# Optimization experiments

Hardware: AMD Instinct MI355X
Metric: run time of the kernel (lower is better)

Reference implementation:

```python
"""Hybrid bidirectional encoder trunk: DEPTH layers, each with parallel head groups
(differential softmax attention with T5 relative bias | bidirectional chunked GLA |
bidirectional chunkwise retention) behind ONE combined input projection and ONE output
projection, followed by a gated MLP with a centred depthwise convolution; final RMSNorm.

Inputs:  x (BATCH, SEQ, D_MODEL) float32 plus per-layer parameters (see setup_inputs).
Output:  (BATCH, SEQ, D_MODEL).
"""
import math
import jax, jax.numpy as jnp
from jax import lax
import numpy as np

D_MODEL = 2048
BATCH = 2
SEQ = 4096
DEPTH = 4

HEAD_V = 128
N_HEADS_TOTAL = D_MODEL // HEAD_V
DIFF_HEADS = N_HEADS_TOTAL // 2
GLA_HEADS = N_HEADS_TOTAL // 4
RET_HEADS = N_HEADS_TOTAL - DIFF_HEADS - GLA_HEADS
DIFF_QK = HEAD_V // 2
GLA_DK = HEAD_V // 2
GLA_DV = HEAD_V
GLA_GATE_RANK = 16
GLA_TAU = 16.0
GLA_CHUNK = 32
RET_DK = HEAD_V // 2
RET_DV = HEAD_V
RET_CHUNK = 64
ROPE_BASE = 10000.0
N_BUCKETS = 32
MAX_DISTANCE = 128
Q_BLOCK = 128
D_FF = ((8 * D_MODEL // 3 + 255) // 256) * 256
CONV_W = 3
EPS = 1e-6

DIFF_W = DIFF_HEADS * HEAD_V
GLA_W = GLA_HEADS * GLA_DV
RET_W = RET_HEADS * RET_DV
MIX_W = DIFF_W + GLA_W + RET_W
IN_SPLITS = (DIFF_HEADS * 2 * DIFF_QK, DIFF_HEADS * 2 * DIFF_QK, DIFF_W,
             GLA_HEADS * GLA_DK, GLA_HEADS * GLA_DK, GLA_W, GLA_W, GLA_GATE_RANK, GLA_GATE_RANK,
             RET_HEADS * RET_DK, RET_HEADS * RET_DK, RET_W, RET_W)
IN_W = sum(IN_SPLITS)


F32 = jnp.float32


def rmsnorm(x, g):
    xf = x.astype(F32)
    y = xf * lax.rsqrt(jnp.mean(xf * xf, axis=-1, keepdims=True) + EPS)
    return (y * g.astype(F32)).astype(x.dtype)


def split_heads(t, n):
    b, s, _ = t.shape
    return t.reshape(b, s, n, -1).transpose(0, 2, 1, 3)


def head_rmsnorm(o, g):
    of = o.astype(F32)
    of = of * lax.rsqrt(jnp.mean(of * of, axis=-1, keepdims=True) + EPS)
    b, h, t, d = o.shape
    return (of.transpose(0, 2, 1, 3).reshape(b, t, h * d) * g.astype(F32)).astype(o.dtype)


def t5_bucket(rel):
    half = N_BUCKETS // 2
    max_exact = half // 2
    ret = jnp.where(rel > 0, half, 0)
    n = jnp.abs(rel)
    nf = jnp.maximum(n, 1).astype(F32)
    large = max_exact + (jnp.log(nf / max_exact) / math.log(MAX_DISTANCE / max_exact)
                         * (half - max_exact)).astype(jnp.int32)
    large = jnp.minimum(large, half - 1)
    return ret + jnp.where(n < max_exact, n, large)


def rotary(t, positions):
    half = t.shape[-1] // 2
    inv = 1.0 / (ROPE_BASE ** jnp.linspace(0.0, 1.0, half, dtype=F32))
    ang = positions.astype(F32)[:, None] * inv[None, :]
    cos, sin = jnp.cos(ang), jnp.sin(ang)
    t1, t2 = t[..., :half].astype(F32), t[..., half:].astype(F32)
    return jnp.concatenate([t1 * cos - t2 * sin, t1 * sin + t2 * cos], axis=-1).astype(t.dtype)


def diff_attention(q, k, v, lam, bias_rel):
    b, h, t, _ = q.shape
    nb = t // Q_BLOCK
    scale = DIFF_QK ** -0.5
    k1, k2 = k[..., :DIFF_QK], k[..., DIFF_QK:]
    q_blocks = q.reshape(b, h, nb, Q_BLOCK, -1).transpose(2, 0, 1, 3, 4)
    starts = jnp.arange(nb, dtype=jnp.int32) * Q_BLOCK
    key_pos = jnp.arange(t, dtype=jnp.int32)

    def block(args):
        qb, s = args
        q_pos = s + jnp.arange(Q_BLOCK, dtype=jnp.int32)
        bias = bias_rel[:, key_pos[None, :] - q_pos[:, None] + t - 1]
        s1 = jnp.einsum('bhqd,bhkd->bhqk', qb[..., :DIFF_QK], k1).astype(F32) * scale + bias
        s2 = jnp.einsum('bhqd,bhkd->bhqk', qb[..., DIFF_QK:], k2).astype(F32) * scale + bias
        p = jax.nn.softmax(s1, axis=-1) - lam * jax.nn.softmax(s2, axis=-1)
        return jnp.einsum('bhqk,bhkd->bhqd', p.astype(v.dtype), v)

    out = lax.map(block, (q_blocks, starts))
    return out.transpose(1, 2, 0, 3, 4).reshape(b, h, t, -1)


def chunk_states(k_end, v, chunk_decay):
    kv = jnp.einsum('bhnck,bhncv->nbhkv', k_end, v)
    dec = jnp.moveaxis(chunk_decay, 2, 0)[..., None]

    def step(state, inp):
        kv_n, d_n = inp
        return d_n * state + kv_n, state

    init = jnp.zeros(kv.shape[1:], kv.dtype)
    _, prev = lax.scan(step, init, (kv, dec))
    return jnp.moveaxis(prev, 0, 2)


def gla_direction(q, k, v, log_a):
    b, h, t, dk = q.shape
    dv = v.shape[-1]
    c = GLA_CHUNK
    n = t // c
    q, k = q.reshape(b, h, n, c, dk), k.reshape(b, h, n, c, dk)
    v = v.reshape(b, h, n, c, dv)
    cum = jnp.cumsum(log_a.astype(F32).reshape(b, h, n, c, dk), axis=3)
    last = cum[..., -1:, :]
    lower = jnp.tril(jnp.ones((c, c), dtype=bool))
    pair = jnp.where(lower[:, :, None],
                     jnp.exp(jnp.minimum(cum[..., :, None, :] - cum[..., None, :, :], 0.0)), 0.0)
    scores = jnp.einsum('bhnik,bhnjk,bhnijk->bhnij', q, k, pair.astype(q.dtype))
    intra = jnp.einsum('bhnij,bhnjv->bhniv', scores, v)
    states = chunk_states(k * jnp.exp(last - cum).astype(k.dtype), v,
                          jnp.exp(last[..., 0, :]).astype(k.dtype))
    inter = jnp.einsum('bhnik,bhnkv->bhniv', q * jnp.exp(cum).astype(q.dtype), states)
    return (intra + inter).reshape(b, h, t, dv)


def retention_direction(q, k, v, log_gamma):
    b, h, t, dk = q.shape
    dv = v.shape[-1]
    c = RET_CHUNK
    n = t // c
    q, k = q.reshape(b, h, n, c, dk), k.reshape(b, h, n, c, dk)
    v = v.reshape(b, h, n, c, dv)
    pos = jnp.arange(c, dtype=F32)
    rel = pos[:, None] - pos[None, :]
    lg = log_gamma.astype(F32)
    decay = jnp.where(rel >= 0, jnp.exp(lg[:, None, None] * jnp.maximum(rel, 0.0)), 0.0)
    scores = jnp.einsum('bhnid,bhnjd->bhnij', q, k) * decay[None, :, None].astype(q.dtype)
    intra = jnp.einsum('bhnij,bhnjv->bhniv', scores, v)
    xi = jnp.exp(lg[:, None] * (pos + 1.0))
    zeta = jnp.exp(lg[:, None] * (c - 1.0 - pos))
    chunk_dec = jnp.broadcast_to(jnp.exp(lg * c)[None, :, None, None], (b, h, n, dk))
    states = chunk_states(k * zeta[None, :, None, :, None].astype(k.dtype), v, chunk_dec.astype(k.dtype))
    inter = jnp.einsum('bhnid,bhndv->bhniv', q, states) * xi[None, :, None, :, None].astype(q.dtype)
    return (intra + inter).reshape(b, h, t, dv)


def flip_t(z):
    return jnp.flip(z, axis=2)


def hybrid_mixer(h, w_in, lam_params, lam_init, bias_rel, gate_w, gate_b,
                 decay_logit, head_gain, w_o):
    t = h.shape[1]
    proj = h @ w_in
    split_idx = [int(i) for i in np.cumsum(IN_SPLITS)[:-1]]
    (dq, dk, dv, gq, gk, gv, gr, ga_f, ga_b, rq, rk, rv, rg) = jnp.split(proj, split_idx, axis=-1)
    g_diff = head_gain[:DIFF_W]
    g_gla = head_gain[DIFF_W:DIFF_W + GLA_W]
    g_ret = head_gain[DIFF_W + GLA_W:]

    lp = lam_params.astype(F32)
    lam = jnp.exp(jnp.sum(lp[0] * lp[1])) - jnp.exp(jnp.sum(lp[2] * lp[3])) + lam_init
    a_out = diff_attention(split_heads(dq, DIFF_HEADS), split_heads(dk, DIFF_HEADS),
                           split_heads(dv, DIFF_HEADS), lam, bias_rel)
    a_out = head_rmsnorm(a_out, g_diff) * (1.0 - lam_init)

    q = split_heads(gq, GLA_HEADS) * (GLA_DK ** -0.5)
    k = split_heads(gk, GLA_HEADS)
    v = split_heads(gv, GLA_HEADS)
    la_f = split_heads(jax.nn.log_sigmoid((ga_f @ gate_w[0] + gate_b[0]).astype(F32)) / GLA_TAU, GLA_HEADS)
    la_b = split_heads(jax.nn.log_sigmoid((ga_b @ gate_w[1] + gate_b[1]).astype(F32)) / GLA_TAU, GLA_HEADS)
    o = gla_direction(q, k, v, la_f) + flip_t(gla_direction(flip_t(q), flip_t(k), flip_t(v), flip_t(la_b)))
    b_out = head_rmsnorm(o, g_gla) * jax.nn.silu(gr)

    pos = jnp.arange(t, dtype=jnp.int32)
    q = rotary(split_heads(rq, RET_HEADS), pos)
    k = rotary(split_heads(rk, RET_HEADS), pos) * (RET_DK ** -0.5)
    v = split_heads(rv, RET_HEADS)
    log_gamma = jax.nn.log_sigmoid(decay_logit.astype(F32))
    o = retention_direction(q, k, v, log_gamma[0]) + flip_t(
        retention_direction(flip_t(q), flip_t(k), flip_t(v), log_gamma[1]))
    c_out = head_rmsnorm(o, g_ret) * jax.nn.silu(rg)

    merged = jnp.concatenate([a_out, b_out, c_out], axis=-1).astype(h.dtype)
    return merged @ w_o


def conv_ffn(h, w_up, conv_w, conv_b, w_down):
    t = h.shape[1]
    u = h @ w_up
    pad = CONV_W // 2
    up = jnp.pad(u, ((0, 0), (pad, pad), (0, 0)))
    u = sum(up[:, i:i + t] * conv_w[i] for i in range(CONV_W)) + conv_b
    a, g = jnp.split(u, 2, axis=-1)
    return (a * jax.nn.silu(g)) @ w_down


def setup_inputs(seed: int = 0) -> dict:
    key = jax.random.key(seed)
    ks = jax.random.split(key, 16)
    nrm = jax.random.normal
    base_logit = jnp.log(2.0 ** (5.0 + jnp.arange(RET_HEADS, dtype=F32)) - 1.0)
    return {
        'x': nrm(ks[0], (BATCH, SEQ, D_MODEL), F32),
        'ln1_g': 1.0 + 0.02 * nrm(ks[1], (DEPTH, D_MODEL), F32),
        'w_in': nrm(ks[2], (DEPTH, D_MODEL, IN_W), F32) * D_MODEL ** -0.5,
        'diff_lambda': 0.1 * nrm(ks[3], (DEPTH, 4, DIFF_QK), F32),
        'rel_bias': 0.5 * nrm(ks[4], (N_BUCKETS, DIFF_HEADS), F32),
        'gla_gate_w': nrm(ks[5], (DEPTH, 2, GLA_GATE_RANK, GLA_HEADS * GLA_DK), F32) * GLA_GATE_RANK ** -0.5,
        'gla_gate_b': 0.1 * nrm(ks[6], (DEPTH, 2, GLA_HEADS * GLA_DK), F32),
        'ret_decay_logit': base_logit + 0.05 * nrm(ks[7], (DEPTH, 2, RET_HEADS), F32),
        'head_gain': 1.0 + 0.02 * nrm(ks[8], (DEPTH, MIX_W), F32),
        'w_o': nrm(ks[9], (DEPTH, MIX_W, D_MODEL), F32) * MIX_W ** -0.5,
        'ln2_g': 1.0 + 0.02 * nrm(ks[10], (DEPTH, D_MODEL), F32),
        'w_up': nrm(ks[11], (DEPTH, D_MODEL, 2 * D_FF), F32) * D_MODEL ** -0.5,
        'conv_w': nrm(ks[12], (DEPTH, CONV_W, 2 * D_FF), F32) * CONV_W ** -0.5,
        'conv_b': 0.02 * nrm(ks[13], (DEPTH, 2 * D_FF), F32),
        'w_down': nrm(ks[14], (DEPTH, D_FF, D_MODEL), F32) * D_FF ** -0.5,
        'final_g': 1.0 + 0.02 * nrm(ks[15], (D_MODEL,), F32),
    }


def reference(x, ln1_g, w_in, diff_lambda, rel_bias, gla_gate_w, gla_gate_b, ret_decay_logit,
              head_gain, w_o, ln2_g, w_up, conv_w, conv_b, w_down, final_g):
    t = x.shape[1]
    rel = jnp.arange(-(t - 1), t, dtype=jnp.int32)
    bias_rel = rel_bias.astype(F32)[t5_bucket(rel)].T
    for layer in range(DEPTH):
        lam_init = 0.8 - 0.6 * math.exp(-0.3 * layer)
        h = rmsnorm(x, ln1_g[layer])
        x = x + hybrid_mixer(h, w_in[layer], diff_lambda[layer], lam_init, bias_rel,
                             gla_gate_w[layer], gla_gate_b[layer], ret_decay_logit[layer],
                             head_gain[layer], w_o[layer])
        h = rmsnorm(x, ln2_g[layer])
        x = x + conv_ffn(h, w_up[layer], conv_w[layer], conv_b[layer], w_down[layer])
    return rmsnorm(x, final_g)
```

## Files before the change

### kernel.hip

```cpp
#include <hip/hip_runtime.h>
#include <hip/hip_cooperative_groups.h>
#include <cstdio>
#include <cstdint>
namespace cg = cooperative_groups;

#ifndef MK_MULTI
#define MK_MULTI 0
#endif

#ifndef PROBE_SUB
#define PROBE_SUB -1
#endif
#define LAS __attribute__((address_space(3)))
typedef unsigned short bf16_t;
typedef short bf16x8 __attribute__((ext_vector_type(8)));
typedef short s16x4 __attribute__((ext_vector_type(4)));
typedef float f32x2 __attribute__((ext_vector_type(2)));
typedef float f32x4 __attribute__((ext_vector_type(4)));
typedef float f32x16 __attribute__((ext_vector_type(16)));
typedef unsigned u32x2 __attribute__((ext_vector_type(2)));
typedef unsigned u32x4 __attribute__((ext_vector_type(4)));

constexpr int NB = 2, T = 4096, M = NB * T, D = 2048, INW = 6176, INP = 6400, DFF = 5632, UPW = 2 * DFF, DEPTH = 4;
constexpr int OQ = 0, OKK = 1024, OV = 2048, GQ = 3072, GK = 3328, GV = 3584, GR = 4096, RQ = 4608, RK = 4864, RV = 5120, RG = 5632, GAF = 6144, GAB = 6160, NGEMM_IN = 6144;
constexpr int SRC_GA = 4608, SRC_RK = 4896, SRC_RV = 5152;
constexpr float EPS = 1e-6f;
constexpr int NTHR = 512, NWAVE = 8;
constexpr int BTAB_N = 448, BTAB_OFF = 224;

constexpr size_t MiB = 1u << 20;
constexpr size_t WS_SS = 0;
constexpr size_t SS_BYTES = 1 * MiB;
constexpr size_t WS_BAR = 768 * 1024;
constexpr size_t WS_LAM = 1 * MiB;
constexpr size_t WS_BTAB = 1 * MiB + 4096;
constexpr size_t WS_ROPE = 2 * MiB;
constexpr size_t WS_W = 3 * MiB;
constexpr size_t W_IN = 0, W_O = 25 * MiB, W_UP = 33 * MiB, W_DN = 77 * MiB, W_LAYER = 99 * MiB;
constexpr size_t WS_XB = WS_W + 4 * W_LAYER;
constexpr size_t WS_PROJ = WS_XB + 32 * MiB;
constexpr size_t WS_MRG = WS_PROJ + 100 * MiB;
constexpr size_t WS_U = WS_MRG + 32 * MiB;
constexpr size_t WS_ACT = WS_U + 176 * MiB;
constexpr size_t WS_KVT = WS_ACT + 88 * MiB;
constexpr size_t WS_ST = WS_KVT + 64 * MiB;
constexpr size_t WS_DEC = WS_ST + 32 * MiB;
constexpr size_t WS_O1 = WS_DEC + 1 * MiB;
constexpr size_t WS_END = WS_O1 + 32 * MiB;

constexpr int LDS_BYTES = 131072 + 256 + 11 * 1024 + 512 * 16 + 4096;

__device__ __forceinline__ unsigned cvt_pk_bf16(float lo, float hi) { unsigned r; asm volatile("v_cvt_pk_bf16_f32 %0, %1, %2" : "=v"(r) : "v"(lo), "v"(hi)); return r; }
__device__ __forceinline__ unsigned f2bf(float f) { unsigned u = __builtin_bit_cast(unsigned, f); return (u + 0x7fffu + ((u >> 16) & 1u)) >> 16; }
__device__ __forceinline__ float bf2f(unsigned short h) { return __builtin_bit_cast(float, (unsigned)h << 16); }
__device__ __forceinline__ float bflo(unsigned w) { return __builtin_bit_cast(float, w << 16); }
__device__ __forceinline__ float bfhi(unsigned w) { return __builtin_bit_cast(float, w & 0xffff0000u); }
__device__ __forceinline__ float logsigmoidf(float x) { return fminf(x, 0.f) - __logf(1.f + __expf(-fabsf(x))); }
__device__ __forceinline__ float siluf(float x) { return x * __builtin_amdgcn_rcpf(1.f + __expf(-x)); }
__device__ __forceinline__ float wave_sum(float v) {
#pragma unroll
    for (int o = 1; o < 64; o <<= 1) v += __shfl_xor(v, o);
    return v;
}
#define LDS_WAIT() asm volatile("s_waitcnt lgkmcnt(0)" ::: "memory")
typedef unsigned long long u64_t;
constexpr float SS_FX = 16777216.0f, SS_IFX = 1.0f / 16777216.0f;
__device__ __forceinline__ float ss_rstd(const u64_t* ss, int row) { return __builtin_amdgcn_rsqf((float)ss[row] * (SS_IFX / (float)2048) + 1e-6f); }
__device__ __forceinline__ int otid() { int t = threadIdx.x; asm volatile("" : "+v"(t)); return t; }

namespace pg8 {
constexpr int BM = 256, BK = 64, HALF = 128, HTB = HALF * BK * 2, STAGE_BYTES = 8 * HTB, NXCD = 8, WGM = 4;
__host__ __device__ __forceinline__ int lds_byte(int r, int c) { const int st = (r >> 4) * 2 + (c >> 5), rr = r & 15, cc = c & 31, ob = rr * 64 + cc * 2; return st * 1024 + (ob ^ (((ob >> 9) & 1) << 5)); }
__host__ __device__ __forceinline__ void stage_rc(int b, int& R, int& C) { const int st = b / 1024, sb = b % 1024, swz = sb ^ (((sb >> 9) & 1) << 5); R = (st >> 1) * 16 + swz / 64; C = (st & 1) * 32 + (swz % 64) / 2; }
__host__ __device__ __forceinline__ int perm32(int rho) { const int n = rho >> 4, i = rho & 15; return 8 * (i >> 2) + 4 * n + (i & 3); }
struct Unit { int pm, pn; };
struct Gemm { const bf16_t* A; const bf16_t* Bt; int M, N, K; };
struct StaticOrder {
    int nM, nN, nwg, G, c;
    __host__ __device__ void init(int M_, int N_, int G_, int c_) { nM = M_ / BM; nN = N_ / BM; nwg = nM * nN; G = G_; c = c_; }
    __host__ __device__ bool next(int i, Unit& u) const {
        const long L = (long)i * G + c; if (L >= nwg) return false;
        int wgid = (int)L; { const int q = nwg / NXCD, r = nwg % NXCD, xcd = wgid % NXCD, off = wgid / NXCD; wgid = (xcd < r ? xcd * (q + 1) : r * (q + 1) + (xcd - r) * q) + off; }
        const int nig = WGM * nN, gid = wgid / nig, fm = gid * WGM, gsz = (nM - fm) < WGM ? (nM - fm) : WGM;
        u.pm = fm + ((wgid % nig) % gsz); u.pn = (wgid % nig) / gsz; return true;
    }
    __device__ __forceinline__ void a_ready(const Unit&) const {}
    __device__ __forceinline__ void done(const Unit&) const {}
};

struct EpiScaleBf16 {
    static constexpr bool PERM = true, AFTER_DRAIN = false;
    bf16_t* O; int ldc; const u64_t* ss;
    __device__ __forceinline__ void operator()(const f32x4 (&acc)[2][2][4][2], const Unit& u, int wr, int wc, int fr, int fq) const {
        const int row0 = u.pm * BM + wr * 64 + fr, col0 = u.pn * BM + wc * 32 + 8 * fq;
#pragma unroll
        for (int ai = 0; ai < 2; ++ai)
#pragma unroll
            for (int m = 0; m < 4; ++m) {
                const int row = row0 + ai * HALF + m * 16;
                const float sc = ss_rstd(ss, row);
                bf16_t* rowp = O + (size_t)row * ldc + col0;
#pragma unroll
                for (int bj = 0; bj < 2; ++bj) { const f32x4 v0 = acc[ai][bj][m][0] * sc, v1 = acc[ai][bj][m][1] * sc;
                    u32x4 w; w.x = cvt_pk_bf16(v0[0], v0[1]); w.y = cvt_pk_bf16(v0[2], v0[3]); w.z = cvt_pk_bf16(v1[0], v1[1]); w.w = cvt_pk_bf16(v1[2], v1[3]);
                    *(u32x4*)(rowp + bj * HALF) = w; }
                asm volatile("" ::: "memory");
            }
    }
};

#define DPPF(old, src, ctrl) __builtin_bit_cast(float, __builtin_amdgcn_update_dpp(__builtin_bit_cast(int, (float)(old)), __builtin_bit_cast(int, (float)(src)), (ctrl), 0xf, 0xf, false))
__device__ __forceinline__ f32x4 dpp4_shr1(f32x4 o, f32x4 v) { return (f32x4){DPPF(o[0], v[0], 0x111), DPPF(o[1], v[1], 0x111), DPPF(o[2], v[2], 0x111), DPPF(o[3], v[3], 0x111)}; }
__device__ __forceinline__ f32x4 dpp4_shl1(f32x4 o, f32x4 v) { return (f32x4){DPPF(o[0], v[0], 0x101), DPPF(o[1], v[1], 0x101), DPPF(o[2], v[2], 0x101), DPPF(o[3], v[3], 0x101)}; }
__device__ __forceinline__ f32x4 dpp4_ror1(f32x4 v) { return (f32x4){DPPF(v[0], v[0], 0x121), DPPF(v[1], v[1], 0x121), DPPF(v[2], v[2], 0x121), DPPF(v[3], v[3], 0x121)}; }
__device__ __forceinline__ f32x4 dpp4_ror15(f32x4 v) { return (f32x4){DPPF(v[0], v[0], 0x12f), DPPF(v[1], v[1], 0x12f), DPPF(v[2], v[2], 0x12f), DPPF(v[3], v[3], 0x12f)}; }
struct EpiConvGate {
    static constexpr bool PERM = true, AFTER_DRAIN = false;
    bf16_t* ACT; const u64_t* ss; const float* cw; const float* cb; float* HB; LAS float* HL;
    __device__ __forceinline__ void operator()(f32x4 (&acc)[2][2][4][2], const Unit& u, int wr, int wc, int fr_in, int fq_in) const {
        int fr = fr_in, fq = fq_in; asm volatile("" : "+v"(fr), "+v"(fq));
        const int wv = wr * 4 + wc;
        LAS float* PAL = HL + 9 * 256; LAS float* DMP = HL + 11 * 256 + (wv * 64 + fq * 16 + fr) * 4; LAS float* WL = HL + 11 * 256 + 512 * 4;
        if (wv < 4) { const int cl = wv * 64 + fq * 16 + fr, ch = ((cl >> 7) ? DFF : 0) + u.pn * 128 + (cl & 127);
            WL[cl] = cw[ch]; WL[256 + cl] = cw[UPW + ch]; WL[512 + cl] = cw[2 * UPW + ch]; WL[768 + cl] = cb[ch]; }
#pragma unroll
        for (int ai = 0; ai < 2; ++ai)
#pragma unroll
            for (int m = 0; m < 4; ++m) { asm volatile("" : "+v"(fr)); const float sc = ss_rstd(ss, u.pm * BM + ai * HALF + wr * 64 + m * 16 + fr);
#pragma unroll
                for (int bj = 0; bj < 2; ++bj)
#pragma unroll
                    for (int n = 0; n < 2; ++n) acc[ai][bj][m][n] *= sc; }
        float* hb = HB + (size_t)(u.pm * (UPW / 256) + u.pn) * 1024;
#pragma unroll
        for (int ai = 0; ai < 2; ++ai) { const int blk = 2 * ai + wr;
            asm volatile("" : "+v"(fr), "+v"(fq)); const int lc0 = wc * 32 + 8 * fq;
#pragma unroll
            for (int bj = 0; bj < 2; ++bj)
#pragma unroll
                for (int n = 0; n < 2; ++n) {
                    LAS float* d0 = fr == 0 ? HL + (blk * 2 + 0) * 256 + bj * 128 + lc0 + 4 * n : DMP;
                    LAS float* d1 = fr == 15 ? HL + (blk * 2 + 1) * 256 + bj * 128 + lc0 + 4 * n : DMP;
                    *(LAS f32x4*)d0 = acc[ai][bj][0][n]; *(LAS f32x4*)d1 = acc[ai][bj][3][n]; }
        }
        asm volatile("s_waitcnt lgkmcnt(0)" ::: "memory"); __builtin_amdgcn_s_barrier(); asm volatile("" ::: "memory");
        if (wv == 0) { const int l4 = (fq * 16 + fr) * 4;
            *(f32x4*)(hb + l4) = *(const LAS f32x4*)(HL + l4); *(f32x4*)(hb + 256 + l4) = *(const LAS f32x4*)(HL + 7 * 256 + l4); }
#pragma unroll
        for (int ai = 0; ai < 2; ++ai) { const int blk = 2 * ai + wr;
            const int upslot = blk > 0 ? (blk - 1) * 2 + 1 : 8, dnslot = blk < 3 ? (blk + 1) * 2 : 8;
#pragma unroll
            for (int q = 0; q < 4; ++q) { const int bj = q >> 1, n = q & 1;
                asm volatile("" : "+v"(fr), "+v"(fq)); const int lc0 = wc * 32 + 8 * fq;
                const int cl = bj * 128 + lc0 + 4 * n;
                const f32x4 w0 = *(const LAS f32x4*)(WL + cl), w1 = *(const LAS f32x4*)(WL + 256 + cl), w2 = *(const LAS f32x4*)(WL + 512 + cl), bb = *(const LAS f32x4*)(WL + 768 + cl);
                f32x4 carry = *(const LAS f32x4*)(HL + upslot * 256 + bj * 128 + lc0 + 4 * n);
                const f32x4 hdn = *(const LAS f32x4*)(HL + dnslot * 256 + bj * 128 + lc0 + 4 * n);
#pragma unroll
                for (int m = 0; m < 4; ++m) { const f32x4 cur = acc[ai][bj][m][n];
                    const f32x4 up = dpp4_shr1(carry, cur);
                    const f32x4 nf = m < 3 ? dpp4_ror15(acc[ai][bj][m < 3 ? m + 1 : 3][n]) : hdn;
                    const f32x4 dn = dpp4_shl1(nf, cur);
                    carry = dpp4_ror1(cur);
                    acc[ai][bj][m][n] = w0 * up + w1 * cur + w2 * dn + bb; }
                if (ai == 0) { LAS float* d0 = ((wr == 0) & (fr == 0)) ? PAL + bj * 128 + lc0 + 4 * n : DMP; *(LAS f32x4*)d0 = acc[ai][bj][0][n]; }
                if (ai == 1) { LAS float* d1 = ((wr == 1) & (fr == 15)) ? PAL + 256 + bj * 128 + lc0 + 4 * n : DMP; *(LAS f32x4*)d1 = acc[ai][bj][3][n]; }
// ... 523 lines not shown
            *(unsigned*)(st + idx * 8192 + v * 64 + k2) = cvt_pk_bf16(s0, s1);
            s0 = d.x * s0 + kv.x; s1 = d.y * s1 + kv.y; }
    }
}

__device__ __forceinline__ void r3_item(const Args& a, int L, int item, LAS unsigned char* lds) {
    const int tid = otid(), wid = tid >> 6, lane = tid & 63, r32 = lane & 31, hi = lane >> 5;
    const int b = item >> 9, hl = (item >> 6) & 7, c = item & 63; const long R0 = (long)b * T + c * 64;
    const bf16_t* proj = (const bf16_t*)(a.ws + WS_PROJ);
    __syncthreads();
    build_cum(a, L, hl, R0, proj, lds);
    LAS float* cum = (LAS float*)(lds + L_CUM);
    LAS bf16_t* VT = (LAS bf16_t*)(lds + L_VT); LAS bf16_t* QK = (LAS bf16_t*)(lds + L_QK);
    LAS bf16_t* P = (LAS bf16_t*)(lds + L_P);
    { const int mat = tid >> 8, i = (tid >> 2) & 63, g = tid & 3;
        const int col = mat == 0 ? (hl < 4 ? GQ + hl * 64 : RQ + (hl - 4) * 64) : (hl < 4 ? GK + hl * 64 : RK + (hl - 4) * 64);
        float va[8], vb[8]; load_qk16(a, proj + (R0 + i) * LD + col, hl, c * 64 + i, g, va, vb);
        const float sg = mat == 0 ? 1.f : -1.f;
#pragma unroll
        for (int dir = 0; dir < 2; ++dir) { float ta[8], tb[8];
#pragma unroll
            for (int e = 0; e < 8; ++e) { ta[e] = va[e] * __expf(sg * cum[(dir * 64 + i) * 64 + g * 8 + e]); tb[e] = vb[e] * __expf(sg * cum[(dir * 64 + i) * 64 + 32 + g * 8 + e]); }
            LAS bf16_t* dst = QK + ((dir * 2 + mat) * 64 + i) * PT;
            *(LAS u32x4*)(dst + g * 8) = pack8(ta); *(LAS u32x4*)(dst + 32 + g * 8) = pack8(tb); } }
    { const int j = tid >> 3, vg = tid & 7; const int vcol = hl < 4 ? GV + hl * 128 : RV + (hl - 4) * 128;
        const bf16_t* vp = proj + (R0 + j) * LD + vcol + vg * 16;
#pragma unroll
        for (int q = 0; q < 2; ++q) { const u32x4 w = *(const u32x4*)(vp + q * 8); const int v0 = vg * 16 + q * 8;
            VT[(v0 + 0) * PT + j] = (bf16_t)(w.x & 0xffff); VT[(v0 + 1) * PT + j] = (bf16_t)(w.x >> 16); VT[(v0 + 2) * PT + j] = (bf16_t)(w.y & 0xffff); VT[(v0 + 3) * PT + j] = (bf16_t)(w.y >> 16);
            VT[(v0 + 4) * PT + j] = (bf16_t)(w.z & 0xffff); VT[(v0 + 5) * PT + j] = (bf16_t)(w.z >> 16); VT[(v0 + 6) * PT + j] = (bf16_t)(w.w & 0xffff); VT[(v0 + 7) * PT + j] = (bf16_t)(w.w >> 16); } }
    __syncthreads();
    { const int dir = wid >> 2, it = (wid >> 1) & 1, jt = wid & 1; f32x16 sc = f32x16{};
        const LAS bf16_t* Qt = QK + ((dir * 2 + 0) * 64) * PT; const LAS bf16_t* Kt = QK + ((dir * 2 + 1) * 64) * PT;
#pragma unroll
        for (int ks = 0; ks < 4; ++ks) { const bf16x8 av = *(const LAS bf16x8*)(Kt + (jt * 32 + r32) * PT + ks * 16 + hi * 8), bv = *(const LAS bf16x8*)(Qt + (it * 32 + r32) * PT + ks * 16 + hi * 8);
            sc = __builtin_amdgcn_mfma_f32_32x32x16_bf16(av, bv, sc, 0, 0, 0); }
        const int i = it * 32 + r32;
#pragma unroll
        for (int g4 = 0; g4 < 4; ++g4) { float v[4];
#pragma unroll
            for (int e = 0; e < 4; ++e) { const int j = jt * 32 + 8 * g4 + 4 * hi + e; const bool keep = dir == 0 ? (j <= i) : (j >= i); v[e] = keep ? sc[g4 * 4 + e] : 0.f; }
            u32x2 w; w.x = cvt_pk_bf16(v[0], v[1]); w.y = cvt_pk_bf16(v[2], v[3]);
            *(LAS u32x2*)(P + (dir * 64 + i) * PT + jt * 32 + 8 * g4 + 4 * hi) = w; } }
    __syncthreads();
    { const int it = wid >> 2, vt = wid & 3; f32x16 acc = f32x16{};
        bf16x8 stf[2][4];
#pragma unroll
        for (int dir = 0; dir < 2; ++dir) { const bf16_t* stp = (const bf16_t*)(a.ws + WS_ST) + (size_t)seqidx(b, hl, dir, c) * 8192 + (vt * 32 + r32) * 64 + hi * 8;
#pragma unroll
            for (int ks = 0; ks < 4; ++ks) stf[dir][ks] = *(const bf16x8*)(stp + ks * 16); }
#pragma unroll
        for (int dir = 0; dir < 2; ++dir) { const LAS bf16_t* Qt = QK + ((dir * 2 + 0) * 64) * PT;
#pragma unroll
            for (int ks = 0; ks < 4; ++ks) { const bf16x8 av = *(const LAS bf16x8*)(P + (dir * 64 + it * 32 + r32) * PT + ks * 16 + hi * 8), bv = *(const LAS bf16x8*)(VT + (vt * 32 + r32) * PT + ks * 16 + hi * 8);
                acc = __builtin_amdgcn_mfma_f32_32x32x16_bf16(av, bv, acc, 0, 0, 0); }
#pragma unroll
            for (int ks = 0; ks < 4; ++ks) { const bf16x8 av = *(const LAS bf16x8*)(Qt + (it * 32 + r32) * PT + ks * 16 + hi * 8), bv = stf[dir][ks];
                acc = __builtin_amdgcn_mfma_f32_32x32x16_bf16(av, bv, acc, 0, 0, 0); } }
        __syncthreads();
        LAS float* OL = (LAS float*)(lds + L_OL);
#pragma unroll
        for (int r = 0; r < 16; ++r) OL[(it * 32 + crow(r, hi)) * OLP + vt * 32 + r32] = acc[r]; }
    __syncthreads();
    { const int row = tid >> 3, seg = tid & 7; const LAS float* op = (const LAS float*)(lds + L_OL) + row * OLP + seg * 16; float ov[16]; float s = 0.f;
#pragma unroll
        for (int e = 0; e < 16; ++e) { ov[e] = op[e]; s += ov[e] * ov[e]; }
        s += __shfl_xor(s, 1); s += __shfl_xor(s, 2); s += __shfl_xor(s, 4);
        const float rs = rsqrtf(s * (1.0f / 128.0f) + EPS);
        const int gcol = (hl < 4 ? GR + hl * 128 : RG + (hl - 4) * 128) + seg * 16;
        const bf16_t* gp = proj + (R0 + row) * LD + gcol; const u32x4 g0 = *(const u32x4*)gp, g1 = *(const u32x4*)(gp + 8);
        float gt[16] = {bflo(g0.x), bfhi(g0.x), bflo(g0.y), bfhi(g0.y), bflo(g0.z), bfhi(g0.z), bflo(g0.w), bfhi(g0.w), bflo(g1.x), bfhi(g1.x), bflo(g1.y), bfhi(g1.y), bflo(g1.z), bfhi(g1.z), bflo(g1.w), bfhi(g1.w)};
        const float* hg = a.head_gain + (size_t)L * D + 1024 + hl * 128 + seg * 16;
        float res[16];
#pragma unroll
        for (int e = 0; e < 16; ++e) res[e] = ov[e] * rs * hg[e] * siluf(gt[e]);
        bf16_t* mp = (bf16_t*)(a.ws + WS_MRG) + (R0 + row) * D + 1024 + hl * 128 + seg * 16;
        u32x4 w0, w1; w0.x = cvt_pk_bf16(res[0], res[1]); w0.y = cvt_pk_bf16(res[2], res[3]); w0.z = cvt_pk_bf16(res[4], res[5]); w0.w = cvt_pk_bf16(res[6], res[7]);
        w1.x = cvt_pk_bf16(res[8], res[9]); w1.y = cvt_pk_bf16(res[10], res[11]); w1.z = cvt_pk_bf16(res[12], res[13]); w1.w = cvt_pk_bf16(res[14], res[15]);
        *(u32x4*)mp = w0; *(u32x4*)(mp + 8) = w1; }
}
}

__device__ __forceinline__ void unpack8(const u32x4 w, float (&v)[8]) { v[0] = bflo(w.x); v[1] = bfhi(w.x); v[2] = bflo(w.y); v[3] = bfhi(w.y); v[4] = bflo(w.z); v[5] = bfhi(w.z); v[6] = bflo(w.w); v[7] = bfhi(w.w); }
__device__ __forceinline__ void conv_fix_panel(const Args& a, int L, int pm) {
    const float* HB = (const float*)(a.ws + WS_U); bf16_t* act = (bf16_t*)(a.ws + WS_ACT);
    const float* cw = a.conv_w + (size_t)L * 3 * UPW;
    const int tid = otid(); constexpr int NTN = UPW / 256;
    for (int idx = tid; idx < 2 * DFF; idx += NTHR) {
        const int side = idx >= DFF ? 1 : 0, ch = idx - side * DFF, pn = ch >> 7, lc = ch & 127, tile = pm * NTN + pn;
        const float* hb = HB + (size_t)tile * 1024;
        float pa = hb[(2 + side) * 256 + lc], pg = hb[(2 + side) * 256 + 128 + lc];
        if (side == 0 && (pm & 15) != 0) { const float* nb = HB + (size_t)(tile - NTN) * 1024 + 256; pa += cw[ch] * nb[lc]; pg += cw[DFF + ch] * nb[128 + lc]; }
        if (side == 1 && (pm & 15) != 15) { const float* nb = HB + (size_t)(tile + NTN) * 1024; pa += cw[2 * UPW + ch] * nb[lc]; pg += cw[2 * UPW + DFF + ch] * nb[128 + lc]; }
        act[(size_t)(pm * 256 + (side ? 255 : 0)) * DFF + ch] = (bf16_t)f2bf(pa * siluf(pg));
    }
}

__device__ __forceinline__ void final_phase(const Args& a) {
    const int tid = otid(); const int lane = tid & 63, gw = blockIdx.x * NWAVE + (tid >> 6), NGW = gridDim.x * NWAVE;
    const u64_t* ss = (const u64_t*)(a.ws + WS_SS) + 8 * M;
    for (int m = gw; m < M; m += NGW) { const float rs = ss_rstd(ss, m); f32x4* xr = (f32x4*)(a.out + (size_t)m * D) + lane; const f32x4* gp = (const f32x4*)a.final_g + lane;
#pragma unroll
        for (int j = 0; j < 8; ++j) { const f32x4 v = xr[64 * j]; xr[64 * j] = v * rs * gp[64 * j]; } }
}


__device__ __forceinline__ void inproj_strip(const bf16_t* __restrict__ xb, const bf16_t* __restrict__ wt, const u64_t* ss, bf16_t* proj, int G, int bx, LAS unsigned char* lds) {
    const int tid = otid(), wid = tid >> 6, lane = tid & 63, r32 = lane & 31, hi = lane >> 5;
    LAS float* red = (LAS float*)lds;
    for (int rb = bx; rb < M / 32; rb += G) {
        const bf16_t* ap = xb + (size_t)(rb * 32 + r32) * D + wid * 256 + hi * 8;
        const bf16_t* bp = wt + (size_t)(GAF + r32) * D + wid * 256 + hi * 8;
        f32x16 acc = f32x16{};
#pragma unroll
        for (int ks = 0; ks < 16; ++ks) { const bf16x8 av = *(const bf16x8*)(ap + ks * 16), bv = *(const bf16x8*)(bp + ks * 16);
            acc = __builtin_amdgcn_mfma_f32_32x32x16_bf16(av, bv, acc, 0, 0, 0); }
        __syncthreads();
#pragma unroll
        for (int r = 0; r < 16; ++r) red[(wid * 32 + ((r & 3) + 8 * (r >> 2) + 4 * hi)) * 33 + r32] = acc[r];
        __syncthreads();
        for (int o = tid; o < 1024; o += NTHR) { const int row = o >> 5, col = o & 31; float v = 0.f;
#pragma unroll
            for (int w = 0; w < 8; ++w) v += red[(w * 32 + row) * 33 + col];
            proj[(size_t)(rb * 32 + row) * INP + GAF + col] = (bf16_t)f2bf(v * ss_rstd(ss, rb * 32 + row)); }
    }
    __syncthreads();
}

#define XB_TMO      128
#define XB_XCNT(j)  (256  + 64 * (j))
#define XB_XSUB(j)  (1280 + 64 * (j))
#define XB_XGEN(j)  (2304 + 64 * (j))
#define XB_TOP      3328
#define XB_TOPGEN   3392
#define XCD_BAR_WORDS 3456
#define XB_SPIN_CAP (1u << 18)
__device__ __forceinline__ unsigned xb_ld(unsigned* p)              { return __hip_atomic_load(p, __ATOMIC_RELAXED, __HIP_MEMORY_SCOPE_AGENT); }
__device__ __forceinline__ unsigned xb_add(unsigned* p, unsigned v) { return __hip_atomic_fetch_add(p, v, __ATOMIC_RELAXED, __HIP_MEMORY_SCOPE_AGENT); }
__device__ __forceinline__ unsigned xb_xcc_id() { return (unsigned)__builtin_amdgcn_s_getreg((3 << 11) | 20) & 0xFu; }
#define XB_SPIN(cond, bar) do { unsigned _sp = 0; while (cond) { __builtin_amdgcn_s_sleep(1); \
    if ((++_sp & 255u) == 0u) { if (xb_ld(&(bar)[XB_TMO])) break; if (_sp > XB_SPIN_CAP) { atomicAdd(&(bar)[XB_TMO], 1u); break; } } } } while (0)
struct XcdBarrier { unsigned* bar; unsigned x; volatile LAS unsigned* st; };
__device__ __forceinline__ XcdBarrier xcd_barrier_post(unsigned* bar, volatile LAS unsigned* st) {
    XcdBarrier b; b.bar = bar; b.x = xb_xcc_id(); b.st = st;
    if (threadIdx.x == 0) (void)xb_add(&bar[XB_XCNT(b.x)], 1u);
    return b;
}
__device__ __forceinline__ void xcd_barrier_complete(unsigned* bar, unsigned x, unsigned& nloc, unsigned& nx) {
    const unsigned G = gridDim.x * gridDim.y * gridDim.z;
    unsigned sum, cnt, mine, sp = 0u;
    for (;;) {
        sum = 0u; cnt = 0u; mine = 0u;
#pragma unroll
        for (unsigned j = 0; j < 16; ++j) { const unsigned c = xb_ld(&bar[XB_XCNT(j)]); sum += c; cnt += (c > 0u) ? 1u : 0u; mine = (j == x) ? c : mine; }
        if (sum == G) break;
        __builtin_amdgcn_s_sleep(1);
        if ((++sp & 255u) == 0u) { if (xb_ld(&bar[XB_TMO])) break; if (sp > XB_SPIN_CAP) { atomicAdd(&bar[XB_TMO], 1u); break; } }
    }
    nloc = mine > 0u ? mine : 1u; nx = cnt > 0u ? cnt : 1u;
}
__device__ __forceinline__ void xcd_barrier(const XcdBarrier& b) {
    asm volatile("s_waitcnt vmcnt(0)" ::: "memory");
    __syncthreads();
    if (threadIdx.x == 0) {
        unsigned* bar = b.bar;
        __builtin_amdgcn_s_waitcnt(0);
        unsigned nloc = b.st[0], nx = b.st[1];
        if (nloc == 0u) { xcd_barrier_complete(bar, b.x, nloc, nx); b.st[0] = nloc; b.st[1] = nx; }
        const unsigned old = xb_add(&bar[XB_XSUB(b.x)], 1u);
        const unsigned gen = old / nloc;
        if (old + 1u == (gen + 1u) * nloc) {
            __builtin_amdgcn_fence(__ATOMIC_RELEASE, "agent");
            asm volatile("s_waitcnt vmcnt(0)" ::: "memory");
            const unsigned og = xb_add(&bar[XB_TOP], 1u);
            const unsigned tg = og / nx;
            if (og + 1u == (tg + 1u) * nx) xb_add(&bar[XB_TOPGEN], 1u);
            else XB_SPIN(xb_ld(&bar[XB_TOPGEN]) == tg, bar);
            __builtin_amdgcn_fence(__ATOMIC_ACQUIRE, "agent");
            xb_add(&bar[XB_XGEN(b.x)], 1u);
            asm volatile("s_waitcnt vmcnt(0)" ::: "memory");
        } else {
            XB_SPIN(xb_ld(&bar[XB_XGEN(b.x)]) == gen, bar);
            __builtin_amdgcn_fence(__ATOMIC_ACQUIRE, "agent");
            asm volatile("s_waitcnt vmcnt(0)" ::: "memory");
        }
    }
    __syncthreads();
}

constexpr int N_PHASES = 2 + 8 * DEPTH;
#ifndef GEMM_ALIGN
#define GEMM_ALIGN true
#endif
__global__ void __launch_bounds__(NTHR, 2) mega_fwd(Args a0) {
    extern __shared__ __attribute__((aligned(16))) unsigned char lds_raw[];
    LAS unsigned char* lds = (LAS unsigned char*)lds_raw;
    volatile LAS unsigned* MISC = (volatile LAS unsigned*)(lds + 131072);
    if (threadIdx.x < 32) MISC[threadIdx.x] = 0u;
    if (threadIdx.x < 256) ((LAS float*)(lds + 131072 + 256))[8 * 256 + threadIdx.x] = 0.f;
    __syncthreads();
    XcdBarrier gbar; gbar.bar = (unsigned*)(a0.ws + WS_BAR); gbar.x = 0; gbar.st = MISC + 8;
    if (a0.ph_hi - a0.ph_lo > 1) gbar = xcd_barrier_post((unsigned*)(a0.ws + WS_BAR), MISC + 8);
    bool first_sync = true;
#define GRID_SYNC() do { if (first_sync) { cg::this_grid().sync(); first_sync = false; } else xcd_barrier(gbar); } while (0)
    for (int ph = a0.ph_lo; ph < a0.ph_hi; ++ph) {
      int G = gridDim.x, bx = blockIdx.x; asm volatile("" : "+s"(G), "+s"(bx));
      const int vcu = (G % 8 == 0) ? (bx % 8) * (G / 8) + bx / 8 : bx;
      Args a = a0; asm volatile("" : "+s"(a.ws), "+s"(a.out), "+s"(a.x), "+s"(a.ln1_g), "+s"(a.w_in), "+s"(a.diff_lambda), "+s"(a.rel_bias), "+s"(a.gate_w), "+s"(a.gate_b), "+s"(a.decay_logit), "+s"(a.head_gain), "+s"(a.w_o), "+s"(a.ln2_g), "+s"(a.w_up), "+s"(a.conv_w), "+s"(a.conv_b), "+s"(a.w_down), "+s"(a.final_g));
      u64_t* ssb = (u64_t*)(a.ws + WS_SS);
      bf16_t* xb = (bf16_t*)(a.ws + WS_XB); bf16_t* proj = (bf16_t*)(a.ws + WS_PROJ); bf16_t* mrg = (bf16_t*)(a.ws + WS_MRG); bf16_t* actb = (bf16_t*)(a.ws + WS_ACT);
      const int sub_ = (ph == 0) ? 100 : (ph == N_PHASES - 1 ? 101 : ((ph - 1) & 7));
      const int nrep = (PROBE_SUB >= 0 && (sub_ == PROBE_SUB || (sub_ == 1 && (PROBE_SUB == 11 || PROBE_SUB == 12)))) ? 2 : 1;
      if (sub_ == 6) continue;
      for (int rep = 0; rep < nrep; ++rep) {
        if (rep) GRID_SYNC();
        if (ph == 0) {
#ifndef NO_PRO
 phase_prologue(a, lds);
#endif
 }
        else if (ph == N_PHASES - 1) { final_phase(a); }
        else {
            const int L = (ph - 1) >> 3, sub = (ph - 1) & 7;
            const unsigned char* wl = a.ws + WS_W + (size_t)L * W_LAYER;
            if (sub == 0) {
                inproj_strip(xb, (const bf16_t*)(wl + W_IN), ssb + (2 * L) * M, proj, G, bx, lds);
                pg8::Gemm g{xb, (const bf16_t*)(wl + W_IN), M, NGEMM_IN, D}; pg8::StaticOrder S; S.init(M, NGEMM_IN, G, bx);
                pg8::EpiScaleBf16 E{proj, INP, ssb + (2 * L) * M};
#if !defined(NO_GEMM) && !defined(NO_GEMM_A)
                pg8::gemm_phase<pg8::EpiScaleBf16, pg8::StaticOrder, GEMM_ALIGN, true>(lds, g, S, E);
#endif
            } else if (sub == 5) {
                pg8::Gemm g{xb, (const bf16_t*)(wl + W_UP), M, UPW, D}; pg8::StaticOrder S; S.init(M, UPW, G, bx);
                pg8::EpiConvGate E{actb, ssb + (2 * L + 1) * M, a.conv_w + (size_t)L * 3 * UPW, a.conv_b + (size_t)L * UPW, (float*)(a.ws + WS_U), (LAS float*)(lds + 131072 + 256)};
#if !defined(NO_GEMM) && !defined(NO_GEMM_C)
                pg8::gemm_phase<pg8::EpiConvGate, pg8::StaticOrder, true, true>(lds, g, S, E);
#endif
            } else if (sub == 4 || sub == 7) {
                const bool dn = sub == 7;
                pg8::Gemm g{dn ? actb : mrg, (const bf16_t*)(wl + (dn ? W_DN : W_O)), M, D, dn ? DFF : D}; pg8::StaticOrder S; S.init(M, D, G, bx);
                if (dn) { pg8::Unit fu; for (int i = 0; S.next(i, fu); ++i) conv_fix_panel(a, L, fu.pm);
                    asm volatile("s_waitcnt vmcnt(0)" ::: "memory"); __syncthreads(); }
                pg8::EpiResid E{a.out, xb, ssb + (2 * L + (dn ? 2 : 1)) * M};
#if !defined(NO_GEMM) && !defined(NO_GEMM_B)
                pg8::gemm_phase<pg8::EpiResid, pg8::StaticOrder, GEMM_ALIGN, true>(lds, g, S, E);
#endif
            } else if (sub == 1) {
#ifndef NO_R1
                if (!(rep && PROBE_SUB == 12)) for (int it = vcu; it < 1024; it += G) lin::r1_item(a, L, it, lds);
#endif
#ifndef NO_ATT
                const float lam = ((const float*)(a.ws + WS_LAM))[L]; const float li = 0.8f - 0.6f * __expf(-0.3f * (float)L);
                if (!(rep && PROBE_SUB == 11)) for (int u = vcu; u < 256; u += G)
                    att::attn_unit(u >> 7, (u >> 4) & 7, u & 15, proj, (const float*)(a.ws + WS_BTAB), lam, 1.0f - li, a.head_gain + (size_t)L * D,
                                   (float*)(a.ws + WS_O1) + (size_t)bx * 64 * NTHR, mrg, (LAS char*)lds);
#endif
            } else if (sub == 2) {
#ifndef NO_SCAN
                lin::scan_phase(a);
#endif
            } else if (sub == 3) {
#ifndef NO_R3
                for (int it = vcu; it < 1024; it += G) lin::r3_item(a, L, it, lds);
#endif
            }
        }
      }
        if (ph + 1 < a0.ph_hi) GRID_SYNC();
    }
}

extern "C" void kernel_launch(void* const* d_in, const int* in_sizes, int n_in, void* d_out, int out_size, void* d_ws, size_t ws_size, hipStream_t stream) {
    static int grid = 0;
    if (grid == 0) {
        if (n_in != 16 || in_sizes[0] != M * D || out_size != M * D || ws_size < WS_END) {
            fprintf(stderr, "kernel_launch: unexpected shapes (n_in %d in0 %d out %d ws %zu need %zu)\n", n_in, n_in > 0 ? in_sizes[0] : -1, out_size, ws_size, (size_t)WS_END); grid = -1; return; }
        int dev = 0, cus = 0, per_cu = 0;
        hipGetDevice(&dev); hipDeviceGetAttribute(&cus, hipDeviceAttributeMultiprocessorCount, dev);
        if (hipFuncSetAttribute((const void*)mega_fwd, hipFuncAttributeMaxDynamicSharedMemorySize, LDS_BYTES) != hipSuccess) { fprintf(stderr, "kernel_launch: hipFuncSetAttribute failed\n"); grid = -1; return; }
        if (hipOccupancyMaxActiveBlocksPerMultiprocessor(&per_cu, (const void*)mega_fwd, NTHR, LDS_BYTES) != hipSuccess || per_cu < 1) { fprintf(stderr, "kernel_launch: occupancy query says %d\n", per_cu); per_cu = 1; }
        (void)hipGetLastError();
        grid = cus * 1;
        fprintf(stderr, "kernel_launch: grid %d (cus %d, per_cu %d)\n", grid, cus, per_cu);
    }
    if (grid < 0) return;
    hipMemsetAsync((char*)d_ws + WS_SS, 0, SS_BYTES, stream);
    Args a{};
    a.x = (const float*)d_in[0]; a.ln1_g = (const float*)d_in[1]; a.w_in = (const float*)d_in[2]; a.diff_lambda = (const float*)d_in[3]; a.rel_bias = (const float*)d_in[4];
    a.gate_w = (const float*)d_in[5]; a.gate_b = (const float*)d_in[6]; a.decay_logit = (const float*)d_in[7]; a.head_gain = (const float*)d_in[8]; a.w_o = (const float*)d_in[9];
    a.ln2_g = (const float*)d_in[10]; a.w_up = (const float*)d_in[11]; a.conv_w = (const float*)d_in[12]; a.conv_b = (const float*)d_in[13]; a.w_down = (const float*)d_in[14];
    a.final_g = (const float*)d_in[15]; a.out = (float*)d_out; a.ws = (unsigned char*)d_ws;
#if MK_MULTI
    for (int ph = 0; ph < N_PHASES; ++ph) { a.ph_lo = ph; a.ph_hi = ph + 1; hipLaunchKernelGGL(mega_fwd, dim3(grid), dim3(NTHR), LDS_BYTES, stream, a); }
#else
    a.ph_lo = 0; a.ph_hi = N_PHASES;
    void* args[] = {&a};
    hipError_t e = hipLaunchCooperativeKernel((const void*)mega_fwd, dim3(grid), dim3(NTHR), args, LDS_BYTES, stream);
    if (e != hipSuccess) fprintf(stderr, "kernel_launch: cooperative launch failed: %s (grid %d)\n", hipGetErrorString(e), grid);
#endif
}
```

Baseline: 5.225 ms.

## Move conv boundary fixup into its own grid phase and tune GEMM group width

The conv halo fixup used to run before the down-projection GEMM, once for every tile a block owned. Since every column tile of the same row panel repeated it, the fixup was done redundantly, up to eight times per panel. It now runs once, spread across the whole grid, in the previously empty phase 6. That phase now also executes its trailing grid barrier, so each layer gains one grid-wide sync. Separately, the workgroup-M grouping width of the tile order is now a per-GEMM parameter, set to 2 for the up-projection GEMM to change its L2 reuse pattern.

```diff
diff --git a/kernel.hip b/kernel.hip
--- a/kernel.hip
+++ b/kernel.hip
@@ -76,12 +76,12 @@
 struct Unit { int pm, pn; };
 struct Gemm { const bf16_t* A; const bf16_t* Bt; int M, N, K; };
 struct StaticOrder {
-    int nM, nN, nwg, G, c;
-    __host__ __device__ void init(int M_, int N_, int G_, int c_) { nM = M_ / BM; nN = N_ / BM; nwg = nM * nN; G = G_; c = c_; }
+    int nM, nN, nwg, G, c, wgm;
+    __host__ __device__ void init(int M_, int N_, int G_, int c_, int wgm_ = WGM) { nM = M_ / BM; nN = N_ / BM; nwg = nM * nN; G = G_; c = c_; wgm = wgm_; }
     __host__ __device__ bool next(int i, Unit& u) const {
         const long L = (long)i * G + c; if (L >= nwg) return false;
         int wgid = (int)L; { const int q = nwg / NXCD, r = nwg % NXCD, xcd = wgid % NXCD, off = wgid / NXCD; wgid = (xcd < r ? xcd * (q + 1) : r * (q + 1) + (xcd - r) * q) + off; }
-        const int nig = WGM * nN, gid = wgid / nig, fm = gid * WGM, gsz = (nM - fm) < WGM ? (nM - fm) : WGM;
+        const int nig = wgm * nN, gid = wgid / nig, fm = gid * wgm, gsz = (nM - fm) < wgm ? (nM - fm) : wgm;
         u.pm = fm + ((wgid % nig) % gsz); u.pn = (wgid % nig) / gsz; return true;
     }
     __device__ __forceinline__ void a_ready(const Unit&) const {}
@@ -771,12 +771,12 @@
 }
 
 __device__ __forceinline__ void unpack8(const u32x4 w, float (&v)[8]) { v[0] = bflo(w.x); v[1] = bfhi(w.x); v[2] = bflo(w.y); v[3] = bfhi(w.y); v[4] = bflo(w.z); v[5] = bfhi(w.z); v[6] = bflo(w.w); v[7] = bfhi(w.w); }
-__device__ __forceinline__ void conv_fix_panel(const Args& a, int L, int pm) {
+__device__ __forceinline__ void conv_phase(const Args& a, int L) {
     const float* HB = (const float*)(a.ws + WS_U); bf16_t* act = (bf16_t*)(a.ws + WS_ACT);
     const float* cw = a.conv_w + (size_t)L * 3 * UPW;
-    const int tid = otid(); constexpr int NTN = UPW / 256;
-    for (int idx = tid; idx < 2 * DFF; idx += NTHR) {
-        const int side = idx >= DFF ? 1 : 0, ch = idx - side * DFF, pn = ch >> 7, lc = ch & 127, tile = pm * NTN + pn;
+    const int tid = otid(); constexpr int NTN = UPW / 256, NTILE = (M / 256) * NTN;
+    for (int idx = blockIdx.x * NTHR + tid; idx < NTILE * 256; idx += gridDim.x * NTHR) {
+        const int tile = idx >> 8, side = (idx >> 7) & 1, lc = idx & 127, pm = tile / NTN, pn = tile % NTN, ch = pn * 128 + lc;
         const float* hb = HB + (size_t)tile * 1024;
         float pa = hb[(2 + side) * 256 + lc], pg = hb[(2 + side) * 256 + 128 + lc];
         if (side == 0 && (pm & 15) != 0) { const float* nb = HB + (size_t)(tile - NTN) * 1024 + 256; pa += cw[ch] * nb[lc]; pg += cw[DFF + ch] * nb[128 + lc]; }
@@ -881,6 +881,15 @@
 #ifndef GEMM_ALIGN
 #define GEMM_ALIGN true
 #endif
+#ifndef WGM_IN
+#define WGM_IN 4
+#endif
+#ifndef WGM_UP
+#define WGM_UP 2
+#endif
+#ifndef WGM_RES
+#define WGM_RES 4
+#endif
 __global__ void __launch_bounds__(NTHR, 2) mega_fwd(Args a0) {
     extern __shared__ __attribute__((aligned(16))) unsigned char lds_raw[];
     LAS unsigned char* lds = (LAS unsigned char*)lds_raw;
@@ -900,7 +909,6 @@
       bf16_t* xb = (bf16_t*)(a.ws + WS_XB); bf16_t* proj = (bf16_t*)(a.ws + WS_PROJ); bf16_t* mrg = (bf16_t*)(a.ws + WS_MRG); bf16_t* actb = (bf16_t*)(a.ws + WS_ACT);
       const int sub_ = (ph == 0) ? 100 : (ph == N_PHASES - 1 ? 101 : ((ph - 1) & 7));
       const int nrep = (PROBE_SUB >= 0 && (sub_ == PROBE_SUB || (sub_ == 1 && (PROBE_SUB == 11 || PROBE_SUB == 12)))) ? 2 : 1;
-      if (sub_ == 6) continue;
       for (int rep = 0; rep < nrep; ++rep) {
         if (rep) GRID_SYNC();
         if (ph == 0) {
@@ -914,22 +922,20 @@
             const unsigned char* wl = a.ws + WS_W + (size_t)L * W_LAYER;
             if (sub == 0) {
                 inproj_strip(xb, (const bf16_t*)(wl + W_IN), ssb + (2 * L) * M, proj, G, bx, lds);
-                pg8::Gemm g{xb, (const bf16_t*)(wl + W_IN), M, NGEMM_IN, D}; pg8::StaticOrder S; S.init(M, NGEMM_IN, G, bx);
+                pg8::Gemm g{xb, (const bf16_t*)(wl + W_IN), M, NGEMM_IN, D}; pg8::StaticOrder S; S.init(M, NGEMM_IN, G, bx, WGM_IN);
                 pg8::EpiScaleBf16 E{proj, INP, ssb + (2 * L) * M};
 #if !defined(NO_GEMM) && !defined(NO_GEMM_A)
                 pg8::gemm_phase<pg8::EpiScaleBf16, pg8::StaticOrder, GEMM_ALIGN, true>(lds, g, S, E);
 #endif
             } else if (sub == 5) {
-                pg8::Gemm g{xb, (const bf16_t*)(wl + W_UP), M, UPW, D}; pg8::StaticOrder S; S.init(M, UPW, G, bx);
+                pg8::Gemm g{xb, (const bf16_t*)(wl + W_UP), M, UPW, D}; pg8::StaticOrder S; S.init(M, UPW, G, bx, WGM_UP);
                 pg8::EpiConvGate E{actb, ssb + (2 * L + 1) * M, a.conv_w + (size_t)L * 3 * UPW, a.conv_b + (size_t)L * UPW, (float*)(a.ws + WS_U), (LAS float*)(lds + 131072 + 256)};
 #if !defined(NO_GEMM) && !defined(NO_GEMM_C)
                 pg8::gemm_phase<pg8::EpiConvGate, pg8::StaticOrder, true, true>(lds, g, S, E);
 #endif
             } else if (sub == 4 || sub == 7) {
                 const bool dn = sub == 7;
-                pg8::Gemm g{dn ? actb : mrg, (const bf16_t*)(wl + (dn ? W_DN : W_O)), M, D, dn ? DFF : D}; pg8::StaticOrder S; S.init(M, D, G, bx);
-                if (dn) { pg8::Unit fu; for (int i = 0; S.next(i, fu); ++i) conv_fix_panel(a, L, fu.pm);
-                    asm volatile("s_waitcnt vmcnt(0)" ::: "memory"); __syncthreads(); }
+                pg8::Gemm g{dn ? actb : mrg, (const bf16_t*)(wl + (dn ? W_DN : W_O)), M, D, dn ? DFF : D}; pg8::StaticOrder S; S.init(M, D, G, bx, WGM_RES);
                 pg8::EpiResid E{a.out, xb, ssb + (2 * L + (dn ? 2 : 1)) * M};
 #if !defined(NO_GEMM) && !defined(NO_GEMM_B)
                 pg8::gemm_phase<pg8::EpiResid, pg8::StaticOrder, GEMM_ALIGN, true>(lds, g, S, E);
@@ -951,6 +957,10 @@
             } else if (sub == 3) {
 #ifndef NO_R3
                 for (int it = vcu; it < 1024; it += G) lin::r3_item(a, L, it, lds);
+#endif
+            } else {
+#ifndef NO_CONV
+                conv_phase(a, L);
 #endif
             }
         }
```

Measured after the change: 5.155 ms (median of 3 runs). About the same (-1.3%).
